# Kernel optimization log

Hardware: AMD Instinct MI355X
Metric: run time of the kernel (lower is better)

The kernel has to match this reference:

```python
import jax, jax.numpy as jnp
from jax import lax
import numpy as np

D_MODEL = 1024
BATCH = 8
SEQ = 4096
DEPTH = 2

HEAD_DIM = 64
ROPE_THETA = 500000.0
PARTIAL_ROT = HEAD_DIM // 4
NORM_EPS = 1e-6
Q_BLOCK = 128

NSA_HEADS = 8
NSA_GROUPS = 2
NSA_REP = NSA_HEADS // NSA_GROUPS
CMP_LEN = 32
CMP_STRIDE = 16
CMP_HID = 4 * HEAD_DIM
SLC_LEN = 64
SLC_TOPK = 16
WIN = 512
NSA_Q_BLOCK = 32

FOX_HEADS = 8

MLA_HEADS = 8
MLA_Q_LORA = 384
MLA_KV_LORA = 256
MLA_NOPE = 64
MLA_ROPE = 32
MLA_V = 64

D_FF = 2816
CONV_W = 3

NSA_W = NSA_HEADS * HEAD_DIM
NSA_KV_W = NSA_GROUPS * HEAD_DIM
FOX_W = FOX_HEADS * HEAD_DIM
MLA_W = MLA_HEADS * MLA_V

IN_SIZES = (
    NSA_W,
    6 * NSA_KV_W,
    3 * NSA_HEADS,
    3 * FOX_W,
    FOX_HEADS,
    MLA_Q_LORA,
    MLA_KV_LORA,
    MLA_ROPE,
    3 * D_MODEL,
)
N_IN = NSA_W + 6 * NSA_KV_W + 3 * NSA_HEADS + 3 * FOX_W + FOX_HEADS + MLA_Q_LORA + MLA_KV_LORA + MLA_ROPE + 3 * D_MODEL


def rms_norm(x, g):
    xf = x.astype(jnp.float32)
    y = xf * lax.rsqrt(jnp.mean(xf * xf, axis=-1, keepdims=True) + NORM_EPS)
    return (y * g.astype(jnp.float32)).astype(x.dtype)


def rotary(x, positions, rot_dim):
    half = rot_dim // 2
    inv_freq = ROPE_THETA ** (-jnp.arange(half, dtype=jnp.float32) / half)
    ang = positions.astype(jnp.float32)[..., None] * inv_freq
    ang = ang.reshape(ang.shape[:2] + (1,) * (x.ndim - 3) + (half,))
    cos, sin = jnp.cos(ang), jnp.sin(ang)
    xr = x[..., :rot_dim].astype(jnp.float32)
    x1, x2 = xr[..., :half], xr[..., half:]
    rot = jnp.concatenate([x1 * cos - x2 * sin, x2 * cos + x1 * sin], axis=-1).astype(x.dtype)
    return jnp.concatenate([rot, x[..., rot_dim:]], axis=-1)


def masked_softmax(s, mask):
    s = jnp.where(mask, s.astype(jnp.float32), -jnp.inf)
    m = jnp.max(s, axis=-1, keepdims=True)
    m = jnp.where(jnp.isfinite(m), m, 0.0)
    p = jnp.exp(s - m)
    return p / jnp.maximum(jnp.sum(p, axis=-1, keepdims=True), 1e-30)


def causal_attention_blocked(q, k, v, scale, log_decay=None):
    B, S, H, _ = q.shape
    dv = v.shape[-1]
    k_pos = jnp.arange(S)
    F = None if log_decay is None else jnp.transpose(log_decay, (0, 2, 1))

    def block(i):
        t0 = i * Q_BLOCK
        qb = lax.dynamic_slice_in_dim(q, t0, Q_BLOCK, axis=1)
        s = jnp.einsum('bqhd,bshd->bhqs', qb, k).astype(jnp.float32) * scale
        if F is not None:
            fq = lax.dynamic_slice_in_dim(F, t0, Q_BLOCK, axis=2)
            s = s + fq[..., None] - F[:, :, None, :]
        q_pos = t0 + jnp.arange(Q_BLOCK)
        p = masked_softmax(s, k_pos[None, :] <= q_pos[:, None])
        return jnp.einsum('bhqs,bshd->bqhd', p.astype(v.dtype), v)

    out = lax.map(block, jnp.arange(S // Q_BLOCK))
    return jnp.moveaxis(out, 0, 1).reshape(B, S, H, dv)


def nsa_mixer(q, kv, gate_logits, positions, pe_k, w1_k, w2_k, pe_v, w1_v, w2_v):
    B, S, _ = q.shape
    G, R, Dh = NSA_GROUPS, NSA_REP, HEAD_DIM
    scale = Dh ** -0.5
    q = q.reshape(B, S, G, R, Dh)
    k_cmp, v_cmp, k_slc, v_slc, k_win, v_win = [t.reshape(B, S, G, Dh) for t in jnp.split(kv, 6, axis=-1)]

    n_cmp = (S - CMP_LEN) // CMP_STRIDE + 1
    blk_idx = CMP_STRIDE * np.arange(n_cmp)[:, None] + np.arange(CMP_LEN)[None, :]

    def compress(t, pe, w1, w2):
        blocks = t[:, blk_idx] + pe[:, None, :]
        blocks = jnp.transpose(blocks, (0, 1, 3, 2, 4)).reshape(B, n_cmp, G, CMP_LEN * Dh)
        return jax.nn.gelu(blocks @ w1) @ w2

    kc = compress(k_cmp, pe_k, w1_k, w2_k)
    vc = compress(v_cmp, pe_v, w1_v, w2_v)
    t_np = np.arange(S)
    cmp_end = CMP_STRIDE * np.arange(n_cmp) + CMP_LEN - 1
    s_cmp = jnp.einsum('bsgrd,bngd->bgrsn', q, kc).astype(jnp.float32) * scale
    p_cmp = masked_softmax(s_cmp, cmp_end[None, :] <= t_np[:, None])
    o_cmp = jnp.einsum('bgrsn,bngd->bsgrd', p_cmp.astype(vc.dtype), vc)

    n_slc = S // SLC_LEN
    c0 = CMP_STRIDE * np.arange(n_cmp)[:, None]
    s0 = SLC_LEN * np.arange(n_slc)[None, :]
    overlap = np.clip(np.minimum(c0 + CMP_LEN, s0 + SLC_LEN) - np.maximum(c0, s0), 0, None) / CMP_LEN
    imp = jnp.einsum('bgrsn,nj->bgsj', p_cmp, jnp.asarray(overlap, jnp.float32))
    cur = t_np // SLC_LEN
    j = np.arange(n_slc)
    forced = (j[None, :] == 0) | (j[None, :] == cur[:, None]) | (j[None, :] == cur[:, None] - 1)
    future = j[None, :] > cur[:, None]
    imp = jnp.where(forced, 1e9, jnp.where(future, -1e9, imp))
    n_top = min(SLC_TOPK, n_slc)
    _, sel = lax.top_k(imp, n_top)

    q_r = rotary(q, positions, PARTIAL_ROT)
    k_slc = rotary(k_slc, positions, PARTIAL_ROT)
    k_win = rotary(k_win, positions, PARTIAL_ROT)
    k_slc_b = jnp.transpose(k_slc.reshape(B, n_slc, SLC_LEN, G, Dh), (0, 3, 1, 2, 4))
    v_slc_b = jnp.transpose(v_slc.reshape(B, n_slc, SLC_LEN, G, Dh), (0, 3, 1, 2, 4))
    pad = ((0, 0), (WIN, 0), (0, 0), (0, 0))
    k_win_p = jnp.pad(k_win, pad)
    v_win_p = jnp.pad(v_win, pad)
    b_ix = jnp.arange(B)[:, None, None, None]
    g_ix = jnp.arange(G)[None, :, None, None]
    QB = NSA_Q_BLOCK

    def block(i):
        t0 = i * QB
        qb = lax.dynamic_slice_in_dim(q_r, t0, QB, axis=1)
        tq = t0 + jnp.arange(QB)
        idx = lax.dynamic_slice_in_dim(sel, t0, QB, axis=2)
        kg = k_slc_b[b_ix, g_ix, idx]
        vg = v_slc_b[b_ix, g_ix, idx]
        s = jnp.einsum('bqgrd,bgqnld->bgrqnl', qb, kg).astype(jnp.float32) * scale
        s_pos = idx[..., None] * SLC_LEN + jnp.arange(SLC_LEN)
        m_sel = (s_pos <= tq[None, None, :, None, None]).reshape(B, G, 1, QB, n_top * SLC_LEN)
        p = masked_softmax(s.reshape(B, G, R, QB, n_top * SLC_LEN), m_sel)
        o_s = jnp.einsum('bgrqk,bgqkd->bqgrd', p.astype(vg.dtype), vg.reshape(B, G, QB, n_top * SLC_LEN, Dh))
        kw = lax.dynamic_slice_in_dim(k_win_p, t0, QB + WIN, axis=1)
        vw = lax.dynamic_slice_in_dim(v_win_p, t0, QB + WIN, axis=1)
        s_w = jnp.einsum('bqgrd,bkgd->bgrqk', qb, kw).astype(jnp.float32) * scale
        kpos = t0 - WIN + jnp.arange(QB + WIN)
        diff = tq[:, None] - kpos[None, :]
        m_win = (kpos[None, :] >= 0) & (diff >= 0) & (diff < WIN)
        p_w = masked_softmax(s_w, m_win)
        o_w = jnp.einsum('bgrqk,bkgd->bqgrd', p_w.astype(vw.dtype), vw)
        return o_s, o_w

    o_slc, o_win = lax.map(block, jnp.arange(S // QB))
    o_slc = jnp.moveaxis(o_slc, 0, 1).reshape(B, S, G, R, Dh)
    o_win = jnp.moveaxis(o_win, 0, 1).reshape(B, S, G, R, Dh)
    g = jax.nn.sigmoid(gate_logits.astype(jnp.float32)).astype(q.dtype).reshape(B, S, G, R, 3)
    o = g[..., 0:1] * o_cmp + g[..., 1:2] * o_slc + g[..., 2:3] * o_win
    return o.reshape(B, S, NSA_W)


def fox_mixer(qkv, f_logits, b_forget):
    B, S, _ = qkv.shape
    q, k, v = [t.reshape(B, S, FOX_HEADS, HEAD_DIM) for t in jnp.split(qkv, 3, axis=-1)]
    log_f = jax.nn.log_sigmoid(f_logits.astype(jnp.float32) + b_forget.astype(jnp.float32))
    F = jnp.cumsum(log_f, axis=1)
    o = causal_attention_blocked(q, k, v, HEAD_DIM ** -0.5, F)
    return o.reshape(B, S, FOX_W)


def mla_mixer(c_q, c_kv, k_rope, positions, q_norm, w_uq, kv_norm, w_ukv):
    B, S, _ = c_q.shape
    H = MLA_HEADS
    q = (rms_norm(c_q, q_norm) @ w_uq).reshape(B, S, H, MLA_NOPE + MLA_ROPE)
    kv = (rms_norm(c_kv, kv_norm) @ w_ukv).reshape(B, S, H, MLA_NOPE + MLA_V)
    q_nope, q_pe = q[..., :MLA_NOPE], rotary(q[..., MLA_NOPE:], positions, MLA_ROPE)
    k_nope, v = kv[..., :MLA_NOPE], kv[..., MLA_NOPE:]
    k_pe = rotary(k_rope, positions, MLA_ROPE)
    qf = jnp.concatenate([q_nope, q_pe], axis=-1)
    kf = jnp.concatenate([k_nope, jnp.broadcast_to(k_pe[:, :, None, :], (B, S, H, MLA_ROPE))], axis=-1)
    o = causal_attention_blocked(qf, kf, v, (MLA_NOPE + MLA_ROPE) ** -0.5)
    return o.reshape(B, S, MLA_W)


def hybrid_mixer(x, positions, norm, w_in, b_forget, pe_k, w1_k, w2_k, pe_v, w1_v, w2_v,
                 q_norm, w_uq, kv_norm, w_ukv, w_br_nsa, w_br_fox, w_br_mla, w_out):
    B, S, D = x.shape
    h = rms_norm(x, norm)
    proj = h @ w_in
    (nsa_q, nsa_kv, nsa_g, fox_qkv, fox_f, mla_cq, mla_ckv, mla_kr, merge_g) = jnp.split(
        proj, np.cumsum(IN_SIZES)[:-1].tolist(), axis=-1)
    o_nsa = nsa_mixer(nsa_q, nsa_kv, nsa_g, positions, pe_k, w1_k, w2_k, pe_v, w1_v, w2_v)
    o_fox = fox_mixer(fox_qkv, fox_f, b_forget)
    o_mla = mla_mixer(mla_cq, mla_ckv, mla_kr, positions, q_norm, w_uq, kv_norm, w_ukv)
    gates = jax.nn.sigmoid(merge_g.astype(jnp.float32)).astype(x.dtype).reshape(B, S, 3, D)
    merged = (gates[:, :, 0] * (o_nsa @ w_br_nsa)
              + gates[:, :, 1] * (o_fox @ w_br_fox)
              + gates[:, :, 2] * (o_mla @ w_br_mla))
    return merged @ w_out


def conv_ffn(x, norm, w_up, conv_w, conv_b, w_down):
    S = x.shape[1]
    h = rms_norm(x, norm)
    u, v = jnp.split(h @ w_up, 2, axis=-1)
    up = jnp.pad(u, ((0, 0), (CONV_W - 1, 0), (0, 0)))
    uc = sum(conv_w[k] * up[:, k:k + S] for k in range(CONV_W)) + conv_b
    return (jax.nn.silu(uc) * v) @ w_down


def setup_inputs(seed: int = 0) -> dict:
    key = jax.random.key(seed)
    ks = jax.random.split(key, 32)
    f32 = jnp.float32
    L = DEPTH

    def nrm(i, shape, scale):
        return jax.random.normal(ks[i], shape, f32) * scale

    x = nrm(0, (BATCH, SEQ, D_MODEL), 1.0)
    positions = (jax.random.randint(ks[1], (BATCH, 1), 0, 1024, dtype=jnp.int32)
                 + jnp.arange(SEQ, dtype=jnp.int32)[None, :])
    return {
        "x": x,
        "positions": positions,
        "mix_norm": 1.0 + nrm(2, (L, D_MODEL), 0.02),
        "w_in": nrm(3, (L, D_MODEL, N_IN), D_MODEL ** -0.5),
        "b_forget": jax.random.uniform(ks[4], (L, FOX_HEADS), f32, 2.0, 6.0),
        "cmp_pe_k": nrm(5, (L, CMP_LEN, HEAD_DIM), 0.1),
# ... rest of the reference not shown
```

## Files before the change

kernel.hip:

```cpp
#include <hip/hip_runtime.h>
#include <hip/hip_cooperative_groups.h>
#include <stdint.h>
#include <stdio.h>
#include <type_traits>
namespace cg = cooperative_groups;

#ifndef ONE_LAUNCH
#define ONE_LAUNCH 1

#endif

#define DI __device__ __forceinline__
typedef unsigned short bf16_t;
typedef short bf16x8 __attribute__((ext_vector_type(8)));
typedef float f32x4 __attribute__((ext_vector_type(4)));
typedef float f32x16 __attribute__((ext_vector_type(16)));
typedef float f32x2 __attribute__((ext_vector_type(2)));
typedef __bf16 bfx2 __attribute__((ext_vector_type(2)));
typedef unsigned u32x4 __attribute__((ext_vector_type(4)));
typedef unsigned u32x2 __attribute__((ext_vector_type(2)));
typedef unsigned long long u64;

constexpr int T_ = 32768, S_ = 4096, NB_ = 8, D_ = 1024, DFF_ = 2816, NIN_ = 6592;
constexpr float EPS_ = 1e-6f;
// ... 339 lines not shown
        *(u32x2*)kp = (u32x2){pk2(o1[0], o1[1]), pk2(o1[2], o1[3])}; *(u32x2*)(kp + 16) = (u32x2){pk2(o2[0], o2[1]), pk2(o2[2], o2[3])};
      }
    } else if (slab != 55) {
      bf16_t* dbuf; int dld, dcol, kind = 0; float qs = 1.f; int cslot = 0;
      if (slab < 8) { dbuf = (bf16_t*)(p.ws + O_NSAQ); dld = 512; dcol = slab * 64; qs = QS64_; }
      else if (slab < 12) { dbuf = (bf16_t*)(p.ws + O_KVCMP); dld = 256; dcol = (slab - 8) * 64; }
      else if (slab < 16) { dbuf = (bf16_t*)(p.ws + (slab < 14 ? O_KSLC : O_KWIN)); dld = 128; dcol = (slab & 1) * 64; kind = 1; }
      else if (slab < 28) { dbuf = (bf16_t*)(p.ws + O_FOXQ); dld = 512; dcol = (slab - 20) * 64; qs = QS64_; }
      else if (slab < 36) { dbuf = (bf16_t*)(p.ws + O_FOXK); dld = 512; dcol = (slab - 28) * 64; }
      else if (slab < 50) { dbuf = (bf16_t*)(p.ws + O_CQ); dld = 384; dcol = (slab - 44) * 64; kind = 2; cslot = slab - 44; }
      else { dbuf = (bf16_t*)(p.ws + O_CKV); dld = 256; dcol = (slab - 50) * 64; kind = 2; cslot = 8 + slab - 50; }
#pragma unroll
      for (int i = 0; i < 8; ++i) {
        const int row = i * 16 + l15, t = trow0 + row; const float rs = rstd_from16(ssq + (size_t)t * 16, 1.f / 1024.f) * qs;
        if (kind == 1) {
          const float* rp = (const float*)(p.ws + O_ROPE8) + (size_t)t * 16 + (quad & 1) * 8;
          f32x4 v, o;
#pragma unroll
          for (int r = 0; r < 4; ++r) { v[r] = acc[i][0][r] * rs; o[r] = __shfl_xor(v[r], 32); }
#pragma unroll
          for (int r = 0; r < 4; ++r) { const float cs = rp[2 * r], sn = rp[2 * r + 1]; v[r] = quad < 2 ? v[r] * cs - o[r] * sn : v[r] * cs + o[r] * sn; }
          stage4(stg, row, quad * 4, v, 1.f);
        } else stage4(stg, row, quad * 4, acc[i][0], rs);
#pragma unroll
        for (int j = 1; j < 4; ++j) stage4(stg, row, j * 16 + quad * 4, acc[i][j], rs);
        if (kind == 2) {
          float s = 0.f;
#pragma unroll
          for (int j = 0; j < 4; ++j) { const f32x4 a = acc[i][j] * rs; s += a[0] * a[0] + a[1] * a[1] + a[2] * a[2] + a[3] * a[3]; }
          s += __shfl_xor(s, 16); s += __shfl_xor(s, 32);
          if (quad == 0) ((float*)(p.ws + O_CSSQ))[(size_t)t * 16 + cslot] = s;
        }
      }
      stage_out<128, 64, STG_LD>(stg, dbuf + (size_t)trow0 * dld + dcol, (size_t)dld, lane);
    }
  }
  __syncthreads();
}
DI void phase_inproj(const Params& p, int layer, unsigned char* smem) {
  xcd_tiles(16, 14, [&](int tm, int tn) {
    const bool vt = (tn == 4 || tn == 9 || tn == 10);
    if (vt) inproj_tile<false>(p, layer, tm, tn, (bf16_t*)smem); else inproj_tile<true>(p, layer, tm, tn, (bf16_t*)smem);
  });
}

template <int KIND> DI void mlaup_tile(const Params& p, int layer, int tm, int tn, bf16_t* smem) {
  const bf16_t* wl = (const bf16_t*)(p.ws + O_W) + (size_t)layer * W_LAYER;
  f32x4 acc[8][4]; zero_acc<8, 4>(acc);
  constexpr int K = KIND == 0 ? 384 : 256;
  RowPtr ap{KIND == 0 ? (const bf16_t*)(p.ws + O_CQ) + (size_t)tm * 256 * 384 : (const bf16_t*)(p.ws + O_CKV) + (size_t)tm * 256 * 256, (size_t)K};
  RowPtr bp{KIND == 0 ? wl + W_UQ + (size_t)tn * 256 * 384 : wl + W_UKV + (size_t)(tn - 3) * 256 * 256, (size_t)K};
  gemm_main<8, 4, KIND != 2>(acc, ap, 64, bp, 64, K / 64, smem);
  const int lane = TIDX() & 63, wid = TIDX() >> 6, wm = wid >> 2, wn = wid & 3, l15 = lane & 15, quad = lane >> 4;
  const float* cssq = (const float*)(p.ws + O_CSSQ);
  bf16_t* stg = smem + wid * STG_WAVE; const int trow0 = tm * 256 + wm * 128;
  if constexpr (KIND == 2) {
    bf16_t* dst = (bf16_t*)(p.ws + O_MLAVT); const int h = (tn - 5) * 4 + wn;
    constexpr int VLD = 136;
#pragma unroll
    for (int i = 0; i < 8; ++i) {
      asm volatile("" ::: "memory");
      const int t0 = trow0 + i * 16 + quad * 4; float rs[4];
#pragma unroll
      for (int r = 0; r < 4; ++r) { const float* c = cssq + (size_t)(t0 + r) * 16 + 8; rs[r] = rsqrtf((c[0] + c[1] + c[2] + c[3]) * (1.f / 256.f) + EPS_); }
#pragma unroll
      for (int j = 0; j < 4; ++j)
        *(u32x2*)(stg + (j * 16 + l15) * VLD + i * 16 + quad * 4) = (u32x2){pk2(acc[i][j][0] * rs[0], acc[i][j][1] * rs[1]), pk2(acc[i][j][2] * rs[2], acc[i][j][3] * rs[3])};
    }
    stage_out<64, 128, VLD>(stg, dst + ((size_t)((trow0 >> 12) * 8 + h) * 64) * S_ + (trow0 & 4095), (size_t)S_, lane);
  } else if constexpr (KIND == 1) {
#pragma unroll
    for (int i = 0; i < 8; ++i) {
      asm volatile("" ::: "memory");
      const int row = i * 16 + l15, t = trow0 + row; const float* c = cssq + (size_t)t * 16;
      const float rs = rsqrtf((c[8] + c[9] + c[10] + c[11]) * (1.f / 256.f) + EPS_);
#pragma unroll
      for (int j = 0; j < 4; ++j) stage4(stg, row, j * 16 + quad * 4, acc[i][j], rs);
    }
    stage_out<128, 64, STG_LD>(stg, (bf16_t*)(p.ws + O_MLAKN) + (size_t)trow0 * 512 + (tn - 3) * 256 + wn * 64, (size_t)512, lane);
  } else {
    const int n0 = tn * 256 + wn * 64, ph = n0 % 96;
#pragma unroll
    for (int i = 0; i < 8; ++i) {
      asm volatile("" ::: "memory");
      const int row = i * 16 + l15, t = trow0 + row; const float* c = cssq + (size_t)t * 16;
      const float rs = rsqrtf((c[0] + c[1] + c[2] + c[3] + c[4] + c[5]) * (1.f / 384.f) + EPS_) * QS96_;
      f32x4 v0 = acc[i][0] * rs, v1 = acc[i][1] * rs, v2 = acc[i][2] * rs, v3 = acc[i][3] * rs;
      if (ph != 0) {
        const float* rp = (const float*)(p.ws + O_ROPE16) + (size_t)t * 32 + quad * 8;
        const f32x4 x1 = ph == 64 ? v0 : v2, x2 = ph == 64 ? v1 : v3; f32x4 o1, o2;
#pragma unroll
        for (int r = 0; r < 4; ++r) { const float cs = rp[2 * r], sn = rp[2 * r + 1]; o1[r] = x1[r] * cs - x2[r] * sn; o2[r] = x2[r] * cs + x1[r] * sn; }
        if (ph == 64) { v0 = o1; v1 = o2; } else { v2 = o1; v3 = o2; }
      }
      stage4(stg, row, quad * 4, v0, 1.f); stage4(stg, row, 16 + quad * 4, v1, 1.f); stage4(stg, row, 32 + quad * 4, v2, 1.f); stage4(stg, row, 48 + quad * 4, v3, 1.f);
    }
    stage_out<128, 64, STG_LD>(stg, (bf16_t*)(p.ws + O_MLAQ) + (size_t)trow0 * 768 + n0, (size_t)768, lane);
  }
  __syncthreads();
}
struct CmpRowPtr { const bf16_t* base; int r0;
  DI unsigned operator()(int r) const { int R = r0 + r; if (R >= 4080) R = 0; const int b = R / 510, rem = R - b * 510, n = rem >> 1, g = rem & 1; return (unsigned)(b * S_ + 16 * n) * 256u + g * 64; }
  DI bool ok(int r) const { return r0 + r < 4080; } };
DI void compress_item(const Params& p, int layer, int item, bf16_t* smem) {
  const int kv = item >> 4, tm = item & 15;
  const bf16_t* wl = (const bf16_t*)(p.ws + O_W) + (size_t)layer * W_LAYER;
  f32x4 acc[8][4]; zero_acc<8, 4>(acc);
  CmpRowPtr ap{(const bf16_t*)(p.ws + O_KVCMP) + kv * 128, tm * 256};
  RowPtr bp{wl + (kv ? W_1V : W_1K), (size_t)2048};
  gemm_main<8, 4, true>(acc, ap, 256, bp, 64, 32, smem);
  const int lane = TIDX() & 63, wid = TIDX() >> 6, wm = wid >> 2, wn = wid & 3, l15 = lane & 15, quad = lane >> 4;
  constexpr int LDH = 264; bf16_t* H = smem;
  const float* b1 = (const float*)(p.ws + O_BIAS1) + (size_t)(layer * 2 + kv) * 16 * 256;
#pragma unroll
  for (int j = 0; j < 4; ++j) {
    asm volatile("" ::: "memory");
    f32x4 bv = {0.f, 0.f, 0.f, 0.f};
    for (int pc = 0; pc < 16; ++pc) bv += *(const f32x4*)(b1 + pc * 256 + wn * 64 + j * 16 + quad * 4);
#pragma unroll
    for (int i = 0; i < 8; ++i) {
      const int row = wm * 128 + i * 16 + l15, col = wn * 64 + j * 16 + quad * 4;
      *(u32x2*)(H + row * LDH + col) = (u32x2){pk2(gelu_tanh(acc[i][j][0] + bv[0]), gelu_tanh(acc[i][j][1] + bv[1])), pk2(gelu_tanh(acc[i][j][2] + bv[2]), gelu_tanh(acc[i][j][3] + bv[3]))};
    }
  }
  __syncthreads();
  f32x4 a2[2][4];
#pragma unroll
  for (int i = 0; i < 2; ++i)
#pragma unroll
    for (int j = 0; j < 4; ++j) a2[i][j] = (f32x4){0.f, 0.f, 0.f, 0.f};
  const bf16_t* w2 = wl + (kv ? W_2V : W_2K);
#pragma unroll
  for (int ks = 0; ks < 8; ++ks) {
    bf16x8 a[2], b[4];
#pragma unroll
    for (int i = 0; i < 2; ++i) a[i] = *(const bf16x8*)(H + (wid * 32 + i * 16 + l15) * LDH + ks * 32 + quad * 8);
#pragma unroll
    for (int j = 0; j < 4; ++j) b[j] = *(const bf16x8*)(w2 + (size_t)(j * 16 + l15) * 256 + ks * 32 + quad * 8);
#pragma unroll
    for (int i = 0; i < 2; ++i)
#pragma unroll
      for (int j = 0; j < 4; ++j) a2[i][j] = mfma16(a[i], b[j], a2[i][j]);
  }
  bf16_t* kc = (bf16_t*)(p.ws + O_KC); bf16_t* vct = (bf16_t*)(p.ws + O_VCT);
#pragma unroll
  for (int i = 0; i < 2; ++i)
#pragma unroll
    for (int r = 0; r < 4; ++r) {
      const int R = tm * 256 + wid * 32 + i * 16 + quad * 4 + r;
      if (R < 4080) {
        const int b = R / 510, rem = R - b * 510, n = rem >> 1, g = rem & 1;
#pragma unroll
        for (int j = 0; j < 4; ++j) {
          const int d = j * 16 + l15; const bf16_t v = f2bf(a2[i][j][r]);
          if (kv == 0) kc[((size_t)(b * 2 + g) * 256 + n) * 64 + d] = v; else vct[((size_t)(b * 2 + g) * 64 + d) * 256 + n] = v;
        }
      }
    }
  __syncthreads();
}
DI void foxscan_item(const Params& p, int item, float* lds) {
  const int b = item >> 3, h = item & 7, tid = TIDX();
  const float* lf = (const float*)(p.ws + O_LOGF) + (size_t)b * S_ * 8 + h; float v[8]; float s = 0.f;
#pragma unroll
  for (int i = 0; i < 8; ++i) { s += lf[(size_t)(tid * 8 + i) * 8]; v[i] = s; }
  lds[tid] = s; __syncthreads();
  float off = 0.f;
  for (int i = 0; i < tid; ++i) off += lds[i];
  float* F2 = (float*)(p.ws + O_F2) + (size_t)(b * 8 + h) * S_ + tid * 8;
#pragma unroll
  for (int i = 0; i < 8; ++i) F2[i] = -(off + v[i]) * LOG2E_;
  __syncthreads();
}
DI void phase_b(const Params& p, int layer, unsigned char* smem) {
  for (int it = blockIdx.x; it < 96; it += gridDim.x) {
    if (it < 32) compress_item(p, layer, it, (bf16_t*)smem);
    else foxscan_item(p, it - 32, (float*)smem);
  }
  xcd_tiles(16, 7, [&](int tm, int tn) {
    if (tn >= 5) mlaup_tile<2>(p, layer, tm, tn, (bf16_t*)smem); else if (tn >= 3) mlaup_tile<1>(p, layer, tm, tn, (bf16_t*)smem); else mlaup_tile<0>(p, layer, tm, tn, (bf16_t*)smem);
  });
}

constexpr int KC_LD = 72, VC_LD = 264;
DI void cmp_item(const Params& p, int item, unsigned char* smem_) {
  const int b = item >> 6, g = (item >> 5) & 1, tt = item & 31, t0 = tt * 128;
  const int tid = TIDX(), lane = tid & 63, wid = tid >> 6, l15 = lane & 15, quad = lane >> 4;
  bf16_t* kcs = (bf16_t*)smem_;
  bf16_t* vcs = kcs + 256 * KC_LD;
  float* imps = (float*)smem_;
  const int nmax = (t0 + 96) >> 4;
  const int nsub = (nmax >> 4) + 1;
  {
    const bf16_t* kcg = (const bf16_t*)(p.ws + O_KC) + (size_t)(b * 2 + g) * 256 * 64; const bf16_t* vcg = (const bf16_t*)(p.ws + O_VCT) + (size_t)(b * 2 + g) * 64 * 256;
    const int nrows = ((nsub + 1) & ~1) * 16;
    for (int e = tid; e < nrows * 8; e += NTHR) {
      const int n = e >> 3, dc = (e & 7) * 8;
      *(u32x4*)(kcs + n * KC_LD + dc) = n < 255 ? *(const u32x4*)(kcg + (size_t)n * 64 + dc) : (u32x4){0u, 0u, 0u, 0u};
    }
    const int ncs = nrows >> 3;
    for (int e = tid; e < 64 * ncs; e += NTHR) {
      const int d = e / ncs, nc = (e - d * ncs) * 8;
      u32x4 v = *(const u32x4*)(vcg + (size_t)d * 256 + nc);
      if (nc + 8 > 255) v[3] &= 0x0000ffffu;
      *(u32x4*)(vcs + d * VC_LD + nc) = v;
    }
  }
  __syncthreads();
  const int tq = t0 + wid * 16 + l15;
  const size_t trow = (size_t)b * S_ + tq;
  float impa[16], p3a[16];
#pragma unroll
  for (int s = 0; s < 16; ++s) { impa[s] = 0.f; p3a[s] = 0.f; }
  const float* gts = (const float*)(p.ws + O_GATES) + trow * 24;
#pragma unroll 1
  for (int r4 = 0; r4 < 4; ++r4) {
    const int head = g * 4 + r4;
    const bf16_t* qp = (const bf16_t*)(p.ws + O_NSAQ) + trow * 512 + head * 64 + quad * 8;
    const bf16x8 q0 = *(const bf16x8*)qp, q1 = *(const bf16x8*)(qp + 32);
    auto score = [&](int s) -> f32x4 {
      const bf16_t* kr = kcs + (s * 16 + l15) * KC_LD + quad * 8;
      f32x4 a = {0.f, 0.f, 0.f, 0.f};
      a = mfma16(*(const bf16x8*)kr, q0, a); a = mfma16(*(const bf16x8*)(kr + 32), q1, a);
#pragma unroll
      for (int r = 0; r < 4; ++r) { const int n = s * 16 + quad * 4 + r; a[r] = (16 * n + 31 <= tq) ? a[r] : -INFINITY; }
      return a;
    };
    float mx = -INFINITY;
#pragma unroll 1
    for (int s = 0; s < nsub; ++s) { const f32x4 a = score(s); mx = fmaxf(mx, fmaxf(fmaxf(a[0], a[1]), fmaxf(a[2], a[3]))); }
    mx = fmaxf(mx, __shfl_xor(mx, 16)); mx = fmaxf(mx, __shfl_xor(mx, 32));
    if (mx == -INFINITY) mx = 0.f;
    float sum = 0.f;
#pragma unroll 1
    for (int s = 0; s < nsub; ++s) { const f32x4 a = score(s); sum += (ex2(a[0] - mx) + ex2(a[1] - mx)) + (ex2(a[2] - mx) + ex2(a[3] - mx)); }
    sum += __shfl_xor(sum, 16); sum += __shfl_xor(sum, 32);
    const float inv = 1.f / fmaxf(sum, 1e-30f);
    f32x4 oacc[4];
#pragma unroll
    for (int j = 0; j < 4; ++j) oacc[j] = (f32x4){0.f, 0.f, 0.f, 0.f};
#pragma unroll
    for (int c = 0; c < 8; ++c) {
      asm volatile("" ::: "memory");
      if (2 * c < nsub) {
        f32x4 pa = score(2 * c), pb = {-INFINITY, -INFINITY, -INFINITY, -INFINITY};
        if (2 * c + 1 < nsub) pb = score(2 * c + 1);
#pragma unroll
        for (int r = 0; r < 4; ++r) { pa[r] = ex2(pa[r] - mx) * inv; pb[r] = ex2(pb[r] - mx) * inv; }
        impa[2 * c] += pa[0] + pa[1] + pa[2] + 0.5f * pa[3]; p3a[2 * c] += pa[3];
        impa[2 * c + 1] += pb[0] + pb[1] + pb[2] + 0.5f * pb[3]; p3a[2 * c + 1] += pb[3];
        const u32x4 pw = {pk2(pa[0], pa[1]), pk2(pa[2], pa[3]), pk2(pb[0], pb[1]), pk2(pb[2], pb[3])};
        const bf16x8 pf = __builtin_bit_cast(bf16x8, pw);
#pragma unroll
        for (int j = 0; j < 4; ++j) {
          const bf16_t* vr = vcs + (j * 16 + l15) * VC_LD + c * 32 + quad * 4;
          const u32x2 lo = *(const u32x2*)vr, hi = *(const u32x2*)(vr + 16);
          const u32x4 vw = {lo[0], lo[1], hi[0], hi[1]};
          oacc[j] = mfma16(__builtin_bit_cast(bf16x8, vw), pf, oacc[j]);
        }
      }
    }
    const float g0 = gts[head * 3 + 0];
    bf16_t* op = (bf16_t*)(p.ws + O_ONSA) + trow * 512 + head * 64 + quad * 4;
#pragma unroll
    for (int j = 0; j < 4; ++j) store4(op + j * 16, oacc[j], g0);
  }
  __syncthreads();
  float* myimp = imps + wid * 1024 + l15 * 64;
  const int cur = tq >> 6;
#pragma unroll
  for (int s = 0; s < 16; ++s) {
    const float up = __shfl(p3a[s], (lane + 48) & 63);
    const float up0 = s ? __shfl(p3a[s ? s - 1 : 0], (lane + 48) & 63) : 0.f;
    const float prev = quad ? up : up0;
    float v = impa[s] + 0.5f * prev;
    const int j = 4 * s + quad;
    if (j == 0 || j == cur || j == cur - 1) v = 1e9f; else if (j > cur) v = -1e9f;
    myimp[j] = v;
  }
  __syncthreads();
  u64* sel = (u64*)(p.ws + O_SEL) + (size_t)(b * 2 + g) * S_ + t0 + wid * 16;
#pragma unroll 1
  for (int q = 0; q < 16; ++q) {
    const float mine = imps[wid * 1024 + q * 64 + lane]; int rank = 0;
#pragma unroll
    for (int i = 0; i < 64; ++i) { const float v = __uint_as_float(__builtin_amdgcn_readlane(__float_as_uint(mine), i)); rank += (v > mine || (v == mine && i < lane)) ? 1 : 0; }
    const u64 m = __ballot(rank < 16);
    if (lane == 0) sel[q] = m;
  }
  __syncthreads();
}
constexpr int PC_ITEMS = NB_ * 2 * 32;
DI void phase_c(const Params& p, unsigned char* smem) { for (int it = blockIdx.x; it < PC_ITEMS; it += gridDim.x) cmp_item(p, it, smem); }

enum { M_FOX = 0, M_MLA = 1, M_WIN = 2, M_SLC = 3 };
template <int MODE> struct ACfg { static constexpr int DQK = MODE == M_MLA ? 96 : 64, KLD = DQK + 8, NKC = DQK / 8 * 64, KCH = (NKC + NTHR - 1) / NTHR, K_ELEMS = 64 * KLD, V_ELEMS = 64 * 72, STAGE = K_ELEMS + V_ELEMS + 128; };
struct AState { f32x16 o[2]; f32x16 mr; float m, l; };

template <int MODE>
DI void flash_pass(AState& st, const bf16x8* qf, u64 tmask, u64 wmask,
                   const bf16_t* kbase, size_t kld, const bf16_t* kpe, const bf16_t* vtbase, const float* fbias,
                   int tq, u64 mysel, bf16_t* smem) {
  typedef ACfg<MODE> C;
  const int tid = TIDX(), lane = tid & 63, l31 = lane & 31, half = lane >> 5;
  u32x4 rk[C::KCH], rv; float rf = 0.f;
  auto gload = [&](int j) {
    const int k0 = j * 64;
#pragma unroll
    for (int i = 0; i < C::KCH; ++i) {
      const int c = tid + NTHR * i;
      if (c < C::NKC) {
        if constexpr (MODE == M_MLA) { const int key = c / 12, dc = c % 12; rk[i] = dc < 8 ? *(const u32x4*)(kbase + (size_t)(k0 + key) * kld + dc * 8) : *(const u32x4*)(kpe + (size_t)(k0 + key) * 32 + (dc - 8) * 8); }
        else { const int key = c >> 3, dc = c & 7; rk[i] = *(const u32x4*)(kbase + (size_t)(k0 + key) * kld + dc * 8); }
      }
    }
    { const int d = tid >> 3, kc = tid & 7; rv = *(const u32x4*)(vtbase + (size_t)d * S_ + k0 + kc * 8); }
    if constexpr (MODE == M_FOX) { if (tid < 64) rf = fbias[k0 + tid]; }
  };
  auto sstore = [&](int buf) {
    bf16_t* Ks = smem + buf * C::STAGE; bf16_t* Vs = Ks + C::K_ELEMS;
#pragma unroll
    for (int i = 0; i < C::KCH; ++i) {
      const int c = tid + NTHR * i;
      if (c < C::NKC) {
        if constexpr (MODE == M_MLA) { const int key = c / 12, dc = c % 12; *(u32x4*)(Ks + key * C::KLD + dc * 8) = rk[i]; }
        else { const int key = c >> 3, dc = c & 7; *(u32x4*)(Ks + key * C::KLD + dc * 8) = rk[i]; }
      }
    }
    {
      const int d = tid >> 3, kc = tid & 7, cgp = kc >> 1, a = kc & 1;
      bf16_t* dst = Vs + d * 72 + cgp * 16 + 4 * a;
      *(u32x2*)dst = (u32x2){rv[0], rv[1]}; *(u32x2*)(dst + 8) = (u32x2){rv[2], rv[3]};
    }
    if constexpr (MODE == M_FOX) { if (tid < 64) ((float*)(Vs + C::V_ELEMS))[tid] = rf; }
  };
  u64 tm = tmask;
  if (tm == 0) return;
  int j = __builtin_ctzll(tm); tm &= tm - 1;
  gload(j); sstore(0); __syncthreads();
  int buf = 0;
  const int tmin = __builtin_amdgcn_readfirstlane(tq - l31), tmax = tmin + 31;
  while (true) {
    const int jn = tm ? __builtin_ctzll(tm) : -1; if (tm) tm &= tm - 1;
    if (jn >= 0) gload(jn);
    bool active = (wmask >> j) & 1;
    if constexpr (MODE == M_SLC) active = active && __any((mysel >> j) & 1);
    if (active) {
      const bf16_t* Ks = smem + buf * C::STAGE; const bf16_t* Vs = Ks + C::K_ELEMS;
      f32x16 s0 = st.mr, s1 = st.mr;
      const bf16_t* kr = Ks + l31 * C::KLD + half * 8;
#pragma unroll
      for (int ks = 0; ks < C::DQK / 16; ++ks) {
        s0 = mfma32(*(const bf16x8*)(kr + ks * 16), qf[ks], s0);
        s1 = mfma32(*(const bf16x8*)(kr + 32 * C::KLD + ks * 16), qf[ks], s1);
      }
      const int k0 = j * 64;
      if constexpr (MODE == M_FOX) {
        const float* fb = (const float*)(Vs + C::V_ELEMS) + 4 * half;
#pragma unroll
        for (int g4 = 0; g4 < 4; ++g4) {
          const f32x4 b0 = *(const f32x4*)(fb + 8 * g4), b1 = *(const f32x4*)(fb + 32 + 8 * g4);
#pragma unroll
          for (int r = 0; r < 4; ++r) { s0[4 * g4 + r] += b0[r]; s1[4 * g4 + r] += b1[r]; }
        }
      }
      bool need = k0 + 63 > tmin;
      if constexpr (MODE == M_WIN) need = need || (k0 <= tmax - 512);
      if constexpr (MODE == M_SLC) {
        if (!need) {
          const bool rsel = ((mysel >> j) & 1) != 0;
          if (!__all(rsel)) {
#pragma unroll
            for (int r = 0; r < 16; ++r) { s0[r] = rsel ? s0[r] : -INFINITY; s1[r] = rsel ? s1[r] : -INFINITY; }
          }
        }
      }
      if (need) {
        const bool rowok = MODE == M_SLC ? ((mysel >> j) & 1) != 0 : true;
#pragma unroll
        for (int r = 0; r < 16; ++r) {
          const int key = k0 + (r & 3) + 8 * (r >> 2) + 4 * half;
          bool ok0 = rowok && key <= tq, ok1 = rowok && key + 32 <= tq;
          if constexpr (MODE == M_WIN) { ok0 = ok0 && (tq - key < 512); ok1 = ok1 && (tq - key - 32 < 512); }
          s0[r] = ok0 ? s0[r] : -INFINITY; s1[r] = ok1 ? s1[r] : -INFINITY;
        }
      }
      int im = (int)0x80000000;
#pragma unroll
      for (int r = 0; r < 16; ++r) im = max(im, max(__float_as_int(s0[r]), __float_as_int(s1[r])));
      im = max(im, __shfl_xor(im, 32));
      constexpr int TBITS = 0x41200000;
      if (__any(im > TBITS)) {
        const float d = im > TBITS ? __int_as_float(im) : 0.f;
        const float a = ex2(-d);
#pragma unroll
        for (int r = 0; r < 16; ++r) { s0[r] -= d; s1[r] -= d; st.o[0][r] *= a; st.o[1][r] *= a; }
        st.l *= a; st.m += d;
#pragma unroll
        for (int r = 0; r < 16; ++r) st.mr[r] = -st.m;
      }
      float sum = 0.f;
#pragma unroll
      for (int r = 0; r < 16; ++r) { s0[r] = ex2(s0[r]); s1[r] = ex2(s1[r]); sum += s0[r] + s1[r]; }
      st.l += sum;
      const bf16_t* vr = Vs + l31 * 72 + half * 8;
#pragma unroll
      for (int c = 0; c < 4; ++c) {
        u32x4 pw;
        if (c < 2) pw = (u32x4){pk2(s0[8 * c + 0], s0[8 * c + 1]), pk2(s0[8 * c + 2], s0[8 * c + 3]), pk2(s0[8 * c + 4], s0[8 * c + 5]), pk2(s0[8 * c + 6], s0[8 * c + 7])};
        else pw = (u32x4){pk2(s1[8 * (c - 2) + 0], s1[8 * (c - 2) + 1]), pk2(s1[8 * (c - 2) + 2], s1[8 * (c - 2) + 3]), pk2(s1[8 * (c - 2) + 4], s1[8 * (c - 2) + 5]), pk2(s1[8 * (c - 2) + 6], s1[8 * (c - 2) + 7])};
        const bf16x8 pf = __builtin_bit_cast(bf16x8, pw);
        st.o[0] = mfma32(*(const bf16x8*)(vr + c * 16), pf, st.o[0]);
        st.o[1] = mfma32(*(const bf16x8*)(vr + 32 * 72 + c * 16), pf, st.o[1]);
      }
    }
    if (jn >= 0) sstore(buf ^ 1);
    __syncthreads();
    if (jn < 0) break;
    j = jn; buf ^= 1;
  }
}
DI void astate_init(AState& s) {
#pragma unroll
  for (int r = 0; r < 16; ++r) { s.o[0][r] = 0.f; s.o[1][r] = 0.f; }
#pragma unroll
  for (int r = 0; r < 16; ++r) s.mr[r] = 0.f;
  s.m = 0.f; s.l = 0.f;
}
DI u64 lowbits(int n) { return n >= 64 ? ~0ull : ((1ull << n) - 1ull); }

template <int MODE> DI void dense_attn_item(const Params& p, int b, int h, int qt, bf16_t* smem) {
  const int lane = TIDX() & 63, wid = TIDX() >> 6, l31 = lane & 31, half = lane >> 5;
  const int t0 = qt * 256, tq = t0 + wid * 32 + l31; const size_t trow = (size_t)b * S_ + tq;
  constexpr int NQ = ACfg<MODE>::DQK / 16;
  bf16x8 qf[NQ];
  const bf16_t* qp = MODE == M_FOX ? (const bf16_t*)(p.ws + O_FOXQ) + trow * 512 + h * 64 : (const bf16_t*)(p.ws + O_MLAQ) + trow * 768 + h * 96;
#pragma unroll
  for (int ks = 0; ks < NQ; ++ks) qf[ks] = *(const bf16x8*)(qp + ks * 16 + half * 8);
  AState st; astate_init(st);
  const u64 tmask = lowbits(4 * qt + 4), wmask = lowbits(((t0 + wid * 32 + 31) >> 6) + 1);
  if constexpr (MODE == M_FOX)
    flash_pass<M_FOX>(st, qf, tmask, wmask, (const bf16_t*)(p.ws + O_FOXK) + (size_t)b * S_ * 512 + h * 64, 512, nullptr,
                      (const bf16_t*)(p.ws + O_FOXVT) + (size_t)(b * 8 + h) * 64 * S_, (const float*)(p.ws + O_F2) + (size_t)(b * 8 + h) * S_, tq, 0ull, smem);
  else
    flash_pass<M_MLA>(st, qf, tmask, wmask, (const bf16_t*)(p.ws + O_MLAKN) + (size_t)b * S_ * 512 + h * 64, 512, (const bf16_t*)(p.ws + O_MLAKPE) + (size_t)b * S_ * 32,
                      (const bf16_t*)(p.ws + O_MLAVT) + (size_t)(b * 8 + h) * 64 * S_, nullptr, tq, 0ull, smem);
  const float l = st.l + __shfl_xor(st.l, 32), inv = 1.f / fmaxf(l, 1e-30f);
  bf16_t* op = (bf16_t*)qp;
#pragma unroll
  for (int dt = 0; dt < 2; ++dt)
#pragma unroll
    for (int g4 = 0; g4 < 4; ++g4) {
      const int d = dt * 32 + g4 * 8 + half * 4;
      *(u32x2*)(op + d) = (u32x2){pk2(st.o[dt][4 * g4] * inv, st.o[dt][4 * g4 + 1] * inv), pk2(st.o[dt][4 * g4 + 2] * inv, st.o[dt][4 * g4 + 3] * inv)};
    }
}
DI void nsa_attn_item(const Params& p, int b, int g, int qt, bf16_t* smem) {
  const int lane = TIDX() & 63, wid = TIDX() >> 6, l31 = lane & 31, half = lane >> 5;
  const int t0 = qt * 64, tw0 = t0 + (wid >> 2) * 32, tq = tw0 + l31, head = g * 4 + (wid & 3); const size_t trow = (size_t)b * S_ + tq;
  bf16x8 qf[4];
  const bf16_t* qp = (const bf16_t*)(p.ws + O_NSAQ) + trow * 512 + head * 64;
#pragma unroll
  for (int ks = 0; ks < 4; ++ks) qf[ks] = *(const bf16x8*)(qp + ks * 16 + half * 8);
  {
    const float* rp = (const float*)(p.ws + O_ROPE8) + trow * 16;
    u32x4 me = __builtin_bit_cast(u32x4, qf[0]), ot;
#pragma unroll
    for (int e = 0; e < 4; ++e) ot[e] = __shfl_xor(me[e], 32);
    unsigned res[4];
#pragma unroll
    for (int e = 0; e < 4; ++e) {
      float o2[2];
#pragma unroll
      for (int u = 0; u < 2; ++u) {
        const int f = 2 * e + u; const float cs = rp[2 * f], sn = rp[2 * f + 1];
        const float a = bf2f((bf16_t)(u ? me[e] >> 16 : me[e] & 0xffffu)), o = bf2f((bf16_t)(u ? ot[e] >> 16 : ot[e] & 0xffffu));
        o2[u] = half == 0 ? a * cs - o * sn : a * cs + o * sn;
      }
      res[e] = pk2(o2[0], o2[1]);
    }
    qf[0] = __builtin_bit_cast(bf16x8, (u32x4){res[0], res[1], res[2], res[3]});
  }
  const float* gts = (const float*)(p.ws + O_GATES) + trow * 24 + head * 3;
  const int cur = t0 >> 6;
  f32x16 res[2];
  {
    AState st; astate_init(st);
    const int first = t0 >= 511 ? (t0 - 511) >> 6 : 0, firstw = tw0 >= 511 ? (tw0 - 511) >> 6 : 0;
    const u64 tmask = lowbits(cur + 1) & ~lowbits(first), wmask = lowbits(cur + 1) & ~lowbits(firstw);
    flash_pass<M_WIN>(st, qf, tmask, wmask, (const bf16_t*)(p.ws + O_KWIN) + (size_t)b * S_ * 128 + g * 64, 128, nullptr,
                      (const bf16_t*)(p.ws + O_VWINT) + (size_t)(b * 2 + g) * 64 * S_, nullptr, tq, 0ull, smem);
    const float l = st.l + __shfl_xor(st.l, 32), sc = gts[2] / fmaxf(l, 1e-30f);
#pragma unroll
    for (int r = 0; r < 16; ++r) { res[0][r] = st.o[0][r] * sc; res[1][r] = st.o[1][r] * sc; }
  }
  {
    AState st; astate_init(st);
    const u64* selp = (const u64*)(p.ws + O_SEL) + (size_t)(b * 2 + g) * S_;
    const u64 mysel = selp[tq];
    const u64 m64 = selp[t0 + lane];
    unsigned lo = (unsigned)m64, hi = (unsigned)(m64 >> 32);
#pragma unroll
    for (int o = 32; o >= 1; o >>= 1) { lo |= __shfl_xor(lo, o); hi |= __shfl_xor(hi, o); }
    const u64 um = (((u64)(unsigned)__builtin_amdgcn_readfirstlane(hi) << 32) | (u64)(unsigned)__builtin_amdgcn_readfirstlane(lo)) & lowbits(cur + 1);
    flash_pass<M_SLC>(st, qf, um, um, (const bf16_t*)(p.ws + O_KSLC) + (size_t)b * S_ * 128 + g * 64, 128, nullptr,
                      (const bf16_t*)(p.ws + O_VSLCT) + (size_t)(b * 2 + g) * 64 * S_, nullptr, tq, mysel, smem);
    const float l = st.l + __shfl_xor(st.l, 32), sc = gts[1] / fmaxf(l, 1e-30f);
#pragma unroll
    for (int r = 0; r < 16; ++r) { res[0][r] += st.o[0][r] * sc; res[1][r] += st.o[1][r] * sc; }
  }
  bf16_t* op = (bf16_t*)(p.ws + O_ONSA) + trow * 512 + head * 64;
#pragma unroll
  for (int dt = 0; dt < 2; ++dt)
#pragma unroll
    for (int g4 = 0; g4 < 4; ++g4) {
      const int d = dt * 32 + g4 * 8 + half * 4;
      const u32x2 oc = *(const u32x2*)(op + d);
      const float c0 = bf2f((bf16_t)(oc[0] & 0xffffu)), c1 = bf2f((bf16_t)(oc[0] >> 16)), c2 = bf2f((bf16_t)(oc[1] & 0xffffu)), c3 = bf2f((bf16_t)(oc[1] >> 16));
      *(u32x2*)(op + d) = (u32x2){pk2(res[dt][4 * g4] + c0, res[dt][4 * g4 + 1] + c1), pk2(res[dt][4 * g4 + 2] + c2, res[dt][4 * g4 + 3] + c3)};
    }
}
constexpr int PD_ITEMS = 16 * 192;
DI void phase_d(const Params& p, unsigned char* smem) {
  for (int it = blockIdx.x; it < PD_ITEMS; it += gridDim.x) {
    const int r = it / 192, w = it % 192, qt = 15 - r;
    if (w < 64) dense_attn_item<M_MLA>(p, w >> 3, w & 7, qt, (bf16_t*)smem);
    else if (w < 128) dense_attn_item<M_FOX>(p, (w - 64) >> 3, (w - 64) & 7, qt, (bf16_t*)smem);
    else { const int i = w - 128, bg = i & 15, q4 = i >> 4; nsa_attn_item(p, bg >> 1, bg & 1, qt * 4 + q4, (bf16_t*)smem); }
  }
}

DI void merge_tile(const Params& p, int layer, int tm, int tn, bf16_t* smem) {
  typedef GemmLds<8, 2> L;
  const bf16_t* wl = (const bf16_t*)(p.ws + O_W) + (size_t)layer * W_LAYER;
  const int tid = TIDX(), lane = tid & 63, wid = tid >> 6, wm = wid >> 2, wn = wid & 3, l15 = lane & 15, quad = lane >> 4;
  f32x4 mg[8][2]; zero_acc<8, 2>(mg);
  f32x4 acc[8][2]; zero_acc<8, 2>(acc);
  unsigned* gsp = (unsigned*)((unsigned char*)smem + 2 * L::STAGE * 2) + tid;
  const bf16_t* la; const bf16_t* lb; unsigned lald, lbld; int laks, lnk;
  auto get_seg = [&](int sg) {
    const int br = sg >> 1;
    if ((sg & 1) == 0) { la = (const bf16_t*)(p.ws + O_XG) + (size_t)tm * 256 * D_; lald = D_; laks = 64; lb = wl + W_G + ((size_t)br * 1024 + tn * 128) * D_; lbld = D_; lnk = 16; }
    else {
      lald = br == 2 ? 768u : 512u; laks = br == 2 ? 96 : 64; lnk = 8; lbld = 512u;
      la = (const bf16_t*)(p.ws + (br == 0 ? O_ONSA : br == 1 ? O_FOXQ : O_MLAQ)) + (size_t)tm * 256 * lald;
      lb = wl + (br == 0 ? W_BN : br == 1 ? W_BF : W_BM) + (size_t)tn * 128 * 512;
    }
  };
  unsigned pa0, pb0; u32x4 ra[4], rb[2];
  auto set_offsets = [&]() { pa0 = (unsigned)(tid >> 3) * lald + (tid & 7) * 8; pb0 = (unsigned)(tid >> 3) * lbld + (tid & 7) * 8; };
  int ls = 0, lkt = 0;
  get_seg(0); set_offsets();
  auto gload_next = [&]() {
    const bf16_t* ab = la + (size_t)lkt * laks; const bf16_t* bb = lb + (size_t)lkt * 64;
#pragma unroll
    for (int i = 0; i < 4; ++i) ra[i] = *(const u32x4*)(ab + pa0 + (size_t)i * 64 * lald);
#pragma unroll
    for (int i = 0; i < 2; ++i) rb[i] = *(const u32x4*)(bb + pb0 + (size_t)i * 64 * lbld);
    if (++lkt == lnk) {
      if (ls + 1 < 6) { ++ls; lkt = 0; get_seg(ls); set_offsets(); } else lkt = lnk - 1;
    }
  };
  auto sstore = [&](int buf) {
    bf16_t* As = smem + buf * L::STAGE; bf16_t* Bs = As + L::A_ELEMS;
#pragma unroll
    for (int i = 0; i < 4; ++i) { const int c = tid + NTHR * i; *(u32x4*)(As + (c >> 3) * LDT + (c & 7) * 8) = ra[i]; }
#pragma unroll
    for (int i = 0; i < 2; ++i) { const int c = tid + NTHR * i; *(u32x4*)(Bs + (c >> 3) * LDT + (c & 7) * 8) = rb[i]; }
  };
  gload_next(); sstore(0); gload_next(); __syncthreads();
  int buf = 0;
#pragma unroll 1
  for (int sg = 0; sg < 6; ++sg) {
    const int nk = (sg & 1) ? 8 : 16;
#pragma unroll 1
    for (int kt = 0; kt < nk; ++kt) {
      sstore(buf ^ 1);
      gload_next();
      __builtin_amdgcn_sched_barrier(0);
      const bf16_t* As = smem + buf * L::STAGE + (wm * 128 + l15) * LDT + quad * 8;
      const bf16_t* Bs = smem + buf * L::STAGE + L::A_ELEMS + (wn * 32 + l15) * LDT + quad * 8;
#pragma unroll
      for (int ks = 0; ks < 2; ++ks) {
        if (ks == 1) asm volatile("" ::: "memory");
        bf16x8 b[2];
#pragma unroll
        for (int j = 0; j < 2; ++j) b[j] = *(const bf16x8*)(Bs + j * 16 * LDT + ks * 32);
#pragma unroll
        for (int i = 0; i < 8; ++i) {
          const bf16x8 a = *(const bf16x8*)(As + i * 16 * LDT + ks * 32);
#pragma unroll
          for (int j = 0; j < 2; ++j) acc[i][j] = mfma16(b[j], a, acc[i][j]);
        }
      }
      __syncthreads();
      buf ^= 1;
    }
    if ((sg & 1) == 0) {
      const int t2 = TIDX(), row0 = tm * 256 + ((t2 >> 8) & 1) * 128 + (t2 & 15);
#pragma unroll
      for (int i = 0; i < 8; ++i) {
        asm volatile("" ::: "memory");
        const float rs = rstd_from16((const float*)(p.ws + O_SSQ) + (size_t)(row0 + i * 16) * 16, 1.f / 1024.f);
#pragma unroll
        for (int j = 0; j < 2; ++j) {
          unsigned w = 0;
#pragma unroll
          for (int r = 0; r < 4; ++r) w |= (unsigned)__float2int_rn(sigmoidf_(acc[i][j][r] * rs) * 255.f) << (8 * r);
          gsp[(i * 2 + j) * NTHR] = w;
        }
      }
    } else {
#pragma unroll
      for (int i = 0; i < 8; ++i)
#pragma unroll
        for (int j = 0; j < 2; ++j) {
          asm volatile("" ::: "memory");
          const unsigned w = gsp[(i * 2 + j) * NTHR];
#pragma unroll
          for (int r = 0; r < 4; ++r) mg[i][j][r] += (float)((w >> (8 * r)) & 0xffu) * (1.f / 255.f) * acc[i][j][r];
        }
    }
    zero_acc<8, 2>(acc);
  }
  const int t3 = TIDX(), lane3 = t3 & 63, wid3 = t3 >> 6;
  bf16_t* stg = smem + wid3 * (128 * 40);
#pragma unroll
  for (int i = 0; i < 8; ++i)
#pragma unroll
    for (int j = 0; j < 2; ++j) *(u32x2*)(stg + (i * 16 + (lane3 & 15)) * 40 + j * 16 + (lane3 >> 4) * 4) = (u32x2){pk2(mg[i][j][0], mg[i][j][1]), pk2(mg[i][j][2], mg[i][j][3])};
  stage_out<128, 32, 40>(stg, (bf16_t*)(p.ws + O_MERGED) + (size_t)(tm * 256 + (wid3 >> 2) * 128) * D_ + tn * 128 + (wid3 & 3) * 32, (size_t)D_, lane3);
  __syncthreads();
}
DI void phase_e(const Params& p, int layer, unsigned char* smem) {
  xcd_tiles(16, 8, [&](int tm, int tn) { merge_tile(p, layer, tm, tn, (bf16_t*)smem); });
}

DI void resid_tile(const Params& p, const bf16_t* A, int K, const bf16_t* W, const float* xold, const float* gnext, int tm, int tn, bf16_t* smem) {
  f32x4 acc[8][4]; zero_acc<8, 4>(acc);
  RowPtr ap{A + (size_t)tm * 256 * K, (size_t)K}, bp{W + (size_t)tn * 256 * K, (size_t)K};
  gemm_main<8, 4, true>(acc, ap, 64, bp, 64, K / 64, smem);
  const int lane = TIDX() & 63, wid = TIDX() >> 6, wm = wid >> 2, wn = wid & 3, l15 = lane & 15, quad = lane >> 4;
  bf16_t* stg = smem + wid * STG_WAVE;
#pragma unroll
  for (int i = 0; i < 8; ++i) {
    const int t = tm * 256 + wm * 128 + i * 16 + l15, c0 = tn * 256 + wn * 64 + quad * 4; float s = 0.f;
#pragma unroll
    for (int j = 0; j < 4; ++j) {
      const size_t off = (size_t)t * D_ + c0 + j * 16;
      const f32x4 xn = *(const f32x4*)(xold + off) + acc[i][j];
      *(f32x4*)(p.out + off) = xn;
      s += xn[0] * xn[0] + xn[1] * xn[1] + xn[2] * xn[2] + xn[3] * xn[3];
      if (gnext) { const f32x4 gv = *(const f32x4*)(gnext + c0 + j * 16); *(u32x2*)(stg + (i * 16 + l15) * STG_LD + j * 16 + quad * 4) = (u32x2){pk2(xn[0] * gv[0], xn[1] * gv[1]), pk2(xn[2] * gv[2], xn[3] * gv[3])}; }
    }
    s += __shfl_xor(s, 16); s += __shfl_xor(s, 32);
    if (quad == 0) ((float*)(p.ws + O_SSQ))[(size_t)t * 16 + tn * 4 + wn] = s;
  }
  if (gnext) stage_out<128, 64, STG_LD>(stg, (bf16_t*)(p.ws + O_XG) + (size_t)(tm * 256 + wm * 128) * D_ + tn * 256 + wn * 64, (size_t)D_, lane);
  __syncthreads();
}
DI void phase_f(const Params& p, int layer, unsigned char* smem) {
  const bf16_t* wl = (const bf16_t*)(p.ws + O_W) + (size_t)layer * W_LAYER;
  xcd_tiles(16, 4, [&](int tm, int tn) { resid_tile(p, (const bf16_t*)(p.ws + O_MERGED), 1024, wl + W_OUT, layer == 0 ? p.x : p.out, p.ffn_norm + layer * D_, tm, tn, (bf16_t*)smem); });
}
DI void phase_h(const Params& p, int layer, unsigned char* smem) {
  const bf16_t* wl = (const bf16_t*)(p.ws + O_W) + (size_t)layer * W_LAYER;
  xcd_tiles(16, 4, [&](int tm, int tn) { resid_tile(p, (const bf16_t*)(p.ws + O_ACT), DFF_, wl + W_DN, p.out, layer == 0 ? p.mix_norm + D_ : nullptr, tm, tn, (bf16_t*)smem); });
}

struct UpRowPtr { const bf16_t* base; int s0;
  DI unsigned operator()(int r) const { const int s = s0 + r; return (unsigned)((s < 0 || s >= S_) ? 0 : s) * (unsigned)D_; }
  DI bool ok(int r) const { const int s = s0 + r; return s >= 0 && s < S_; } };
constexpr int PG_MT = 17;
DI void ffnup_tile(const Params& p, int layer, int b, int mt, int tn, bf16_t* smem) {
  const bf16_t* wl = (const bf16_t*)(p.ws + O_W) + (size_t)layer * W_LAYER;
  f32x4 acc[8][4]; zero_acc<8, 4>(acc);
  const int s0 = 254 * mt - 2;
  UpRowPtr ap{(const bf16_t*)(p.ws + O_XG) + (size_t)b * S_ * D_, s0}; RowPtr bp{wl + W_UP + (size_t)tn * 256 * D_, (size_t)D_};
  gemm_main<8, 4, true>(acc, ap, 64, bp, 64, 16, smem);
  const int tid = TIDX(), lane = tid & 63, wid = tid >> 6, wm = wid >> 2, wn = wid & 3, l15 = lane & 15, quad = lane >> 4;
  constexpr int LDU = 136; bf16_t* U = smem; bf16_t* V = smem + 256 * LDU;
  {
    bf16_t* dstb = (wn < 2 ? U : V) + (wn & 1) * 64 + quad * 4;
#pragma unroll
    for (int i = 0; i < 8; ++i) {
      const int row = wm * 128 + i * 16 + l15, s = s0 + row;
      const float rs = (s >= 0 && s < S_) ? rstd_from16((const float*)(p.ws + O_SSQ) + ((size_t)b * S_ + s) * 16, 1.f / 1024.f) : 0.f;
#pragma unroll
      for (int j = 0; j < 4; ++j) store4(dstb + row * LDU + j * 16, acc[i][j], rs);
    }
  }
  __syncthreads();
  {
    const int cc = tid & 15, cg0 = tn * 128 + cc * 8;
    const float* cw = p.conv_w + (size_t)layer * 3 * DFF_ + cg0; const float* cbp = p.conv_b + (size_t)layer * DFF_ + cg0;
    float w0[8], w1[8], w2[8], cb[8];
#pragma unroll
    for (int e = 0; e < 8; ++e) { w0[e] = cw[e]; w1[e] = cw[DFF_ + e]; w2[e] = cw[2 * DFF_ + e]; cb[e] = cbp[e]; }
    bf16_t* act = (bf16_t*)(p.ws + O_ACT);
#pragma unroll 2
    for (int it = 0; it < 8; ++it) {
      const int row = it * 32 + (tid >> 4), s = s0 + row;
      if (row >= 2 && s < S_) {
        const u32x4 u0 = *(const u32x4*)(U + (row - 2) * LDU + cc * 8), u1 = *(const u32x4*)(U + (row - 1) * LDU + cc * 8), u2 = *(const u32x4*)(U + row * LDU + cc * 8), vv = *(const u32x4*)(V + row * LDU + cc * 8);
        unsigned o[4];
#pragma unroll
        for (int e = 0; e < 4; ++e) {
          float r2[2];
#pragma unroll
          for (int h = 0; h < 2; ++h) {
            const int k = 2 * e + h;
            const float a0 = bf2f((bf16_t)(h ? u0[e] >> 16 : u0[e] & 0xffffu)), a1 = bf2f((bf16_t)(h ? u1[e] >> 16 : u1[e] & 0xffffu)), a2 = bf2f((bf16_t)(h ? u2[e] >> 16 : u2[e] & 0xffffu)), vx = bf2f((bf16_t)(h ? vv[e] >> 16 : vv[e] & 0xffffu));
            const float uc = w0[k] * a0 + w1[k] * a1 + w2[k] * a2 + cb[k];
            r2[h] = uc * sigmoidf_(uc) * vx;
          }
          o[e] = pk2(r2[0], r2[1]);
        }
        __builtin_nontemporal_store((u32x4){o[0], o[1], o[2], o[3]}, (u32x4*)(act + ((size_t)b * S_ + s) * DFF_ + cg0));
      }
    }
  }
  __syncthreads();
// ... 154 lines not shown
```

Baseline: 6.070 ms.

## Deepen attention K/V pipeline to three LDS stages with two register sets

```diff
diff --git a/kernel.hip b/kernel.hip
--- a/kernel.hip
+++ b/kernel.hip
@@ -665,51 +665,48 @@
                    const bf16_t* kbase, size_t kld, const bf16_t* kpe, const bf16_t* vtbase, const float* fbias,
                    int tq, u64 mysel, bf16_t* smem) {
   typedef ACfg<MODE> C;
+  typedef std::integral_constant<int, 0> S0; typedef std::integral_constant<int, 1> S1;
   const int tid = TIDX(), lane = tid & 63, l31 = lane & 31, half = lane >> 5;
-  u32x4 rk[C::KCH], rv; float rf = 0.f;
-  auto gload = [&](int j) {
+  u32x4 rk[2][C::KCH], rv[2]; float rf[2] = {0.f, 0.f};
+  auto gload = [&](int j, auto setc) {
+    constexpr int S = decltype(setc)::value;
     const int k0 = j * 64;
+#pragma unroll
+    for (int i = 0; i < C::KCH; ++i) {
+      const int c0 = tid + NTHR * i, c = c0 < C::NKC ? c0 : C::NKC - 1;
+      if constexpr (MODE == M_MLA) {
+        const int key = c / 12, dc = c % 12;
+        const bf16_t* src = dc < 8 ? kbase + (size_t)(k0 + key) * kld + dc * 8 : kpe + (size_t)(k0 + key) * 32 + (dc - 8) * 8;
+        rk[S][i] = *(const u32x4*)src;
+      } else { const int key = c >> 3, dc = c & 7; rk[S][i] = *(const u32x4*)(kbase + (size_t)(k0 + key) * kld + dc * 8); }
+    }
+    { const int d = tid >> 3, kc = tid & 7; rv[S] = *(const u32x4*)(vtbase + (size_t)d * S_ + k0 + kc * 8); }
+    if constexpr (MODE == M_FOX) rf[S] = fbias[k0 + (tid & 63)];
+  };
+  auto sstore = [&](int stg, auto setc) {
+    constexpr int S = decltype(setc)::value;
+    bf16_t* Ks = smem + stg * C::STAGE; bf16_t* Vs = Ks + C::K_ELEMS;
 #pragma unroll
     for (int i = 0; i < C::KCH; ++i) {
       const int c = tid + NTHR * i;
       if (c < C::NKC) {
-        if constexpr (MODE == M_MLA) { const int key = c / 12, dc = c % 12; rk[i] = dc < 8 ? *(const u32x4*)(kbase + (size_t)(k0 + key) * kld + dc * 8) : *(const u32x4*)(kpe + (size_t)(k0 + key) * 32 + (dc - 8) * 8); }
-        else { const int key = c >> 3, dc = c & 7; rk[i] = *(const u32x4*)(kbase + (size_t)(k0 + key) * kld + dc * 8); }
-      }
-    }
-    { const int d = tid >> 3, kc = tid & 7; rv = *(const u32x4*)(vtbase + (size_t)d * S_ + k0 + kc * 8); }
-    if constexpr (MODE == M_FOX) { if (tid < 64) rf = fbias[k0 + tid]; }
-  };
-  auto sstore = [&](int buf) {
-    bf16_t* Ks = smem + buf * C::STAGE; bf16_t* Vs = Ks + C::K_ELEMS;
-#pragma unroll
-    for (int i = 0; i < C::KCH; ++i) {
-      const int c = tid + NTHR * i;
-      if (c < C::NKC) {
-        if constexpr (MODE == M_MLA) { const int key = c / 12, dc = c % 12; *(u32x4*)(Ks + key * C::KLD + dc * 8) = rk[i]; }
-        else { const int key = c >> 3, dc = c & 7; *(u32x4*)(Ks + key * C::KLD + dc * 8) = rk[i]; }
+        if constexpr (MODE == M_MLA) { const int key = c / 12, dc = c % 12; *(u32x4*)(Ks + key * C::KLD + dc * 8) = rk[S][i]; }
+        else { const int key = c >> 3, dc = c & 7; *(u32x4*)(Ks + key * C::KLD + dc * 8) = rk[S][i]; }
       }
     }
     {
       const int d = tid >> 3, kc = tid & 7, cgp = kc >> 1, a = kc & 1;
       bf16_t* dst = Vs + d * 72 + cgp * 16 + 4 * a;
-      *(u32x2*)dst = (u32x2){rv[0], rv[1]}; *(u32x2*)(dst + 8) = (u32x2){rv[2], rv[3]};
-    }
-    if constexpr (MODE == M_FOX) { if (tid < 64) ((float*)(Vs + C::V_ELEMS))[tid] = rf; }
+      *(u32x2*)dst = (u32x2){rv[S][0], rv[S][1]}; *(u32x2*)(dst + 8) = (u32x2){rv[S][2], rv[S][3]};
+    }
+    if constexpr (MODE == M_FOX) { if (tid < 64) ((float*)(Vs + C::V_ELEMS))[tid] = rf[S]; }
   };
-  u64 tm = tmask;
-  if (tm == 0) return;
-  int j = __builtin_ctzll(tm); tm &= tm - 1;
-  gload(j); sstore(0); __syncthreads();
-  int buf = 0;
   const int tmin = __builtin_amdgcn_readfirstlane(tq - l31), tmax = tmin + 31;
-  while (true) {
-    const int jn = tm ? __builtin_ctzll(tm) : -1; if (tm) tm &= tm - 1;
-    if (jn >= 0) gload(jn);
+  auto compute = [&](int j, int stg) {
     bool active = (wmask >> j) & 1;
     if constexpr (MODE == M_SLC) active = active && __any((mysel >> j) & 1);
     if (active) {
-      const bf16_t* Ks = smem + buf * C::STAGE; const bf16_t* Vs = Ks + C::K_ELEMS;
+      const bf16_t* Ks = smem + stg * C::STAGE; const bf16_t* Vs = Ks + C::K_ELEMS;
       f32x16 s0 = st.mr, s1 = st.mr;
       const bf16_t* kr = Ks + l31 * C::KLD + half * 8;
 #pragma unroll
@@ -777,10 +774,30 @@
         st.o[1] = mfma32(*(const bf16x8*)(vr + 32 * 72 + c * 16), pf, st.o[1]);
       }
     }
-    if (jn >= 0) sstore(buf ^ 1);
+  };
+  u64 tm = tmask;
+  if (tm == 0) return;
+  auto pop = [&]() -> int { if (!tm) return -1; const int j = __builtin_ctzll(tm); tm &= tm - 1; return j; };
+  int t0 = pop(), t1 = pop(), t2 = pop(), t3 = pop();
+  gload(t0, S0{}); gload(t1 >= 0 ? t1 : t0, S1{});
+  sstore(0, S0{}); sstore(1, S1{});
+  gload(t2 >= 0 ? t2 : t0, S0{}); gload(t3 >= 0 ? t3 : t0, S1{});
+  __syncthreads();
+  int stg = 0;
+  auto step = [&](auto setc) -> bool {
+    const int t4 = pop();
+    sstore(stg == 0 ? 2 : stg - 1, setc);
+    gload(t4 >= 0 ? t4 : t0, setc);
+    __builtin_amdgcn_sched_barrier(0);
+    compute(t0, stg);
     __syncthreads();
-    if (jn < 0) break;
-    j = jn; buf ^= 1;
+    if (t1 < 0) return true;
+    t0 = t1; t1 = t2; t2 = t3; t3 = t4; stg = stg == 2 ? 0 : stg + 1;
+    return false;
+  };
+  for (;;) {
+    if (step(S0{})) break;
+    if (step(S1{})) break;
   }
 }
 DI void astate_init(AState& s) {
```

After: 6.016 ms. Within noise of the previous version (-0.9%).
